# Performance work log

Measured on AMD Instinct MI355X. Metric: run time of the kernel, lower is better.

The kernel has to match this reference:

```python
import math
import jax, jax.numpy as jnp
from jax import lax

D_MODEL = 1024
BATCH = 8
SEQ = 2048
DEPTH = 4

BRANCH_WIDTH = 512
N_BRANCH = 3
EPS = 1e-6
NEG_BIG = -1e30
HG_HEADS = 4
HG_DIM = 128
HG_CHUNK = 64
AT_HEADS = 4
AT_DIM = 128
IDX_HEADS = 8
IDX_DIM = 64
TOPK_MAX = 256
Q_BLOCK = 128
ROPE_THETA = 10000.0
S5_GROUP = 16
S5_GROUPS = BRANCH_WIDTH // S5_GROUP
S5_STATE = 64

IN_SPLITS = (
    HG_HEADS * HG_DIM, HG_HEADS * HG_DIM, HG_HEADS * HG_DIM, BRANCH_WIDTH,
    AT_HEADS * AT_DIM, AT_DIM, AT_DIM, BRANCH_WIDTH,
    IDX_HEADS * IDX_DIM, IDX_DIM, IDX_HEADS,
    BRANCH_WIDTH, BRANCH_WIDTH,
    N_BRANCH * D_MODEL,
)
N_IN = 4 * BRANCH_WIDTH + (2 * BRANCH_WIDTH + 2 * AT_DIM) + (IDX_HEADS * IDX_DIM + IDX_DIM + IDX_HEADS) + 2 * BRANCH_WIDTH + N_BRANCH * D_MODEL


def rms_norm(x, g):
    x32 = x.astype(jnp.float32)
    r = lax.rsqrt(jnp.mean(x32 * x32, axis=-1, keepdims=True) + EPS)
    return (x32 * r).astype(x.dtype) * g


def rope_tables(positions, dim):
    inv_freq = ROPE_THETA ** (-jnp.arange(0, dim, 2, dtype=jnp.float32) / dim)
    ang = positions.astype(jnp.float32)[..., None] * inv_freq
    return jnp.cos(ang)[:, :, None, :], jnp.sin(ang)[:, :, None, :]


def apply_rope(x, cos, sin):
    half = x.shape[-1] // 2
    x1 = x[..., :half].astype(jnp.float32)
    x2 = x[..., half:].astype(jnp.float32)
    out = jnp.concatenate([x1 * cos - x2 * sin, x2 * cos + x1 * sin], axis=-1)
    return out.astype(x.dtype)


def split_cols(p):
    out = []
    o = 0
    for n in IN_SPLITS:
        out.append(p[..., o:o + n])
        o += n
    return out


def hgrn2_mixer(q, fz, i, lb, onorm_g):
    B, S, W = q.shape
    C = HG_CHUNK
    NC = S // C
    lb = lb.astype(jnp.float32)
    sg = jax.nn.sigmoid(fz.astype(jnp.float32))
    f = lb + (1.0 - lb) * sg
    log_f = jnp.log(jnp.maximum(f, 1e-30))
    k = 1.0 - f

    def to_chunks(a):
        return a.astype(jnp.float32).reshape(B, NC, C, HG_HEADS, HG_DIM).transpose(1, 0, 3, 2, 4)

    tri = jnp.tril(jnp.ones((C, C), dtype=bool))[None, None, :, :, None]

    def step(state, inp):
        qc, kc, vc, lfc = inp
        b = jnp.cumsum(lfc, axis=2)
        o_inter = jnp.einsum('bhtd,bhde->bhte', qc * jnp.exp(b), state)
        diff = b[:, :, :, None, :] - b[:, :, None, :, :]
        decay = jnp.where(tri, jnp.exp(jnp.where(tri, diff, 0.0)), 0.0)
        scores = jnp.einsum('bhtd,bhsd,bhtsd->bhts', qc, kc, decay)
        o_intra = jnp.einsum('bhts,bhse->bhte', scores, vc)
        b_last = b[:, :, -1:, :]
        k_dec = kc * jnp.exp(b_last - b)
        state = jnp.exp(b_last[:, :, 0, :])[..., None] * state + jnp.einsum('bhsd,bhse->bhde', k_dec, vc)
        return state, o_inter + o_intra

    state0 = jnp.zeros((B, HG_HEADS, HG_DIM, HG_DIM), jnp.float32)
    _, o = lax.scan(step, state0, (to_chunks(q), to_chunks(k), to_chunks(i), to_chunks(log_f)))
    o = o.transpose(1, 0, 3, 2, 4).reshape(B, S, HG_HEADS, HG_DIM).astype(q.dtype)
    o = rms_norm(o, onorm_g)
    return o.reshape(B, S, W)


def dsa_mixer(q, k, v, iq, ik, iw, positions, qn_g, kn_g):
    B, S, _ = q.shape
    topk = min(TOPK_MAX, S // 4)
    NB = S // Q_BLOCK
    cos, sin = rope_tables(positions, AT_DIM)
    cos_i, sin_i = rope_tables(positions, IDX_DIM)
    q = apply_rope(rms_norm(q.reshape(B, S, AT_HEADS, AT_DIM), qn_g), cos, sin)
    k = apply_rope(rms_norm(k[:, :, None, :], kn_g), cos, sin)[:, :, 0, :]
    iq = apply_rope(iq.reshape(B, S, IDX_HEADS, IDX_DIM), cos_i, sin_i)
    ik = apply_rope(ik[:, :, None, :], cos_i, sin_i)[:, :, 0, :]
    scale = 1.0 / math.sqrt(AT_DIM)
    key_pos = jnp.arange(S)

    def blocks(a):
        return jnp.moveaxis(a.reshape((B, NB, Q_BLOCK) + a.shape[2:]), 1, 0)

    def one_block(args):
        qb, iqb, iwb, blk = args
        qpos = blk * Q_BLOCK + jnp.arange(Q_BLOCK)
        rel = jax.nn.relu(jnp.einsum('bqhd,bsd->bqhs', iqb, ik).astype(jnp.float32))
        isc = jnp.einsum('bqhs,bqh->bqs', rel, iwb.astype(jnp.float32))
        causal = key_pos[None, :] <= qpos[:, None]
        isc = jnp.where(causal[None], isc, NEG_BIG)
        _, idx = lax.top_k(isc, topk)
        ksel = jax.vmap(lambda kk, ii: kk[ii])(k, idx)
        vsel = jax.vmap(lambda vv, ii: vv[ii])(v, idx)
        logits = jnp.einsum('bqhd,bqkd->bqhk', qb, ksel).astype(jnp.float32) * scale
        valid = idx <= qpos[None, :, None]
        logits = jnp.where(valid[:, :, None, :], logits, NEG_BIG)
        p = jax.nn.softmax(logits, axis=-1).astype(v.dtype)
        return jnp.einsum('bqhk,bqkd->bqhd', p, vsel)

    out = lax.map(one_block, (blocks(q), blocks(iq), blocks(iw), jnp.arange(NB)))
    return jnp.moveaxis(out, 0, 1).reshape(B, S, AT_HEADS * AT_DIM)


def s5_mixer(u, a_re, a_im, log_dt, b_re, b_im, c_re, c_im, d_skip, glu_w, glu_b):
    B, S, W = u.shape
    f32 = jnp.float32
    ug = u.astype(f32).reshape(B, S, S5_GROUPS, S5_GROUP)
    a_re = a_re.astype(f32); a_im = a_im.astype(f32)
    dt = jnp.exp(log_dt.astype(f32))[:, None]
    mag = jnp.exp(a_re * dt)
    ang = a_im * dt
    abar_re = mag * jnp.cos(ang)
    abar_im = mag * jnp.sin(ang)
    nr = abar_re - 1.0
    ni = abar_im
    den = a_re * a_re + a_im * a_im
    fr = (nr * a_re + ni * a_im) / den
    fi = (ni * a_re - nr * a_im) / den
    b_re = b_re.astype(f32); b_im = b_im.astype(f32)
    bbar_re = fr[..., None] * b_re - fi[..., None] * b_im
    bbar_im = fr[..., None] * b_im + fi[..., None] * b_re
    bu_re = jnp.einsum('bsgc,gpc->bsgp', ug, bbar_re)
    bu_im = jnp.einsum('bsgc,gpc->bsgp', ug, bbar_im)
    ar_t = jnp.broadcast_to(abar_re, bu_re.shape)
    ai_t = jnp.broadcast_to(abar_im, bu_re.shape)

    def combine(e1, e2):
        a1r, a1i, b1r, b1i = e1
        a2r, a2i, b2r, b2i = e2
        return (a2r * a1r - a2i * a1i,
                a2r * a1i + a2i * a1r,
                a2r * b1r - a2i * b1i + b2r,
                a2r * b1i + a2i * b1r + b2i)

    _, _, xr, xi = lax.associative_scan(combine, (ar_t, ai_t, bu_re, bu_im), axis=1)
    y = (jnp.einsum('gcp,bsgp->bsgc', c_re.astype(f32), xr)
         - jnp.einsum('gcp,bsgp->bsgc', c_im.astype(f32), xi))
    y = y.reshape(B, S, W) + d_skip.astype(f32) * u.astype(f32)
    y = jax.nn.gelu(y).astype(u.dtype)
    return y * jax.nn.sigmoid(y @ glu_w + glu_b)


def hybrid_layer(x, c, lb, ada_w, ada_b, norm_g, w_in, hg_onorm_g, at_qnorm_g, at_knorm_g,
                 s5_a_re, s5_a_im, s5_log_dt, s5_b_re, s5_b_im, s5_c_re, s5_c_im, s5_d,
                 s5_glu_w, s5_glu_b, w_branch, w_out, positions):
    B, S, D = x.shape
    mod = jax.nn.silu(c) @ ada_w + ada_b
    shift, scale, gate = jnp.split(mod[:, None, :], 3, axis=-1)
    h = rms_norm(x, norm_g) * (1.0 + scale) + shift
    proj = h @ w_in
    (hg_q, hg_f, hg_i, hg_g, at_q, at_k, at_v, at_g,
     ix_q, ix_k, ix_w, s5_u, s5_g, merge_g) = split_cols(proj)
    ya = hgrn2_mixer(hg_q, hg_f, hg_i, lb, hg_onorm_g) * jax.nn.silu(hg_g)
    yb = dsa_mixer(at_q, at_k, at_v, ix_q, ix_k, ix_w, positions, at_qnorm_g, at_knorm_g) * jax.nn.silu(at_g)
    yc = s5_mixer(s5_u, s5_a_re, s5_a_im, s5_log_dt, s5_b_re, s5_b_im, s5_c_re, s5_c_im,
                  s5_d, s5_glu_w, s5_glu_b) * jax.nn.silu(s5_g)
    ys = jnp.stack([ya, yb, yc], axis=2)
    yd = jnp.einsum('bsnw,nwd->bsnd', ys, w_branch)
    gates = jax.nn.sigmoid(merge_g).reshape(B, S, N_BRANCH, D)
    merged = jnp.einsum('bsnd,bsnd->bsd', gates, yd)
    return x + gate * (merged @ w_out)


def setup_inputs(seed: int = 0) -> dict:
    key = jax.random.key(seed)
    ks = jax.random.split(key, 26)
    f32 = jnp.float32
    L, D, W, G, P = DEPTH, D_MODEL, BRANCH_WIDTH, S5_GROUPS, S5_STATE
    nrm = lambda k, shape, s: jax.random.normal(k, shape, f32) * s
    x = nrm(ks[0], (BATCH, SEQ, D), 1.0)
    c = nrm(ks[1], (BATCH, D), 1.0)
    offsets = jax.random.randint(ks[2], (BATCH, 1), 0, 1024, dtype=jnp.int32)
    positions = (offsets + jnp.arange(SEQ, dtype=jnp.int32)[None, :]).astype(jnp.int32)
    n_idx = jnp.arange(P, dtype=f32)
    return {
        "x": x,
        "c": c,
        "positions": positions,
        "ada_w": nrm(ks[3], (L, D, 3 * D), 0.5 * D ** -0.5),
        "ada_b": nrm(ks[4], (L, 3 * D), 0.02),
        "norm_g": 1.0 + nrm(ks[5], (L, D), 0.01),
        "w_in": nrm(ks[6], (L, D, N_IN), D ** -0.5),
        "hg_lb_logits": nrm(ks[7], (L, HG_HEADS * HG_DIM), 0.1),
        "hg_onorm_g": 1.0 + nrm(ks[8], (L, HG_DIM), 0.01),
        "at_qnorm_g": 1.0 + nrm(ks[9], (L, AT_DIM), 0.01),
        "at_knorm_g": 1.0 + nrm(ks[10], (L, AT_DIM), 0.01),
        "s5_a_re": -0.5 + nrm(ks[11], (L, G, P), 0.01),
        "s5_a_im": math.pi * n_idx[None, None, :] + nrm(ks[12], (L, G, P), 0.01),
        "s5_log_dt": jax.random.uniform(ks[13], (L, G), f32, math.log(1e-3), math.log(1e-1)),
        "s5_b_re": nrm(ks[14], (L, G, P, S5_GROUP), (2.0 * S5_GROUP) ** -0.5),
        "s5_b_im": nrm(ks[15], (L, G, P, S5_GROUP), (2.0 * S5_GROUP) ** -0.5),
        "s5_c_re": nrm(ks[16], (L, G, S5_GROUP, P), (2.0 * P) ** -0.5),
        "s5_c_im": nrm(ks[17], (L, G, S5_GROUP, P), (2.0 * P) ** -0.5),
        "s5_d": nrm(ks[18], (L, W), 1.0),
        "s5_glu_w": nrm(ks[19], (L, W, W), W ** -0.5),
        "s5_glu_b": nrm(ks[20], (L, W), 0.02),
        "w_branch": nrm(ks[21], (L, N_BRANCH, W, D), W ** -0.5),
        "w_out": nrm(ks[22], (L, D, D), D ** -0.5),
    }


def reference(x, c, positions, ada_w, ada_b, norm_g, w_in, hg_lb_logits, hg_onorm_g,
              at_qnorm_g, at_knorm_g, s5_a_re, s5_a_im, s5_log_dt, s5_b_re, s5_b_im,
              s5_c_re, s5_c_im, s5_d, s5_glu_w, s5_glu_b, w_branch, w_out):
    p = jax.nn.softmax(hg_lb_logits.astype(jnp.float32), axis=0)
    lb_all = jnp.cumsum(p, axis=0) - p[0:1]
    for l in range(DEPTH):
        x = hybrid_layer(x, c, lb_all[l], ada_w[l], ada_b[l], norm_g[l], w_in[l], hg_onorm_g[l],
                         at_qnorm_g[l], at_knorm_g[l], s5_a_re[l], s5_a_im[l], s5_log_dt[l],
                         s5_b_re[l], s5_b_im[l], s5_c_re[l], s5_c_im[l], s5_d[l],
                         s5_glu_w[l], s5_glu_b[l], w_branch[l], w_out[l], positions)
    return x
```

## Files before the change

kernel.hip:

```cpp
#include <hip/hip_runtime.h>
#include <hip/hip_cooperative_groups.h>
#include <hip/hip_fp16.h>
#include <cstdio>
namespace cg = cooperative_groups;

constexpr int D = 1024, NB = 8, S = 2048, T = NB * S, NL = 4, W = 512, NIN = 8008, NPK = 8192;
constexpr int C_S5U = 3912, C_MG = 4936;
constexpr float EPS = 1e-6f;
constexpr int LDS_BYTES = 135168;
#define LAS __attribute__((address_space(3)))
typedef _Float16 h8 __attribute__((ext_vector_type(8)));
typedef _Float16 h2 __attribute__((ext_vector_type(2)));
typedef float f32x4 __attribute__((ext_vector_type(4)));
typedef unsigned u32x4 __attribute__((ext_vector_type(4)));

struct Params {
    const float *x, *c; const int* pos;
    const float *ada_w, *ada_b, *norm_g, *w_in, *lb_logits, *onorm_g, *qn_g, *kn_g;
    const float *a_re, *a_im, *log_dt, *b_re, *b_im, *c_re, *c_im, *s5_d, *glu_w, *glu_b, *w_branch, *w_out;
    float* out;
    float *mod, *lb, *abar, *bbar, *ropeA, *ropeI;
    __half *win16, *wb16, *wo16, *wglu16;
    __half *h16, *q16, *v16, *hgg16, *atq16, *atk16, *atv16, *atg16, *ixq16, *ixk16, *s5u16, *s5g16, *mg16, *ys, *ypre16, *merged16;
    float *lf32, *ixw32, *mp32; unsigned* dbg; unsigned* mask; unsigned* xbar; __half *kf16, *vf16, *ikf16; __half* stT16; float* dec32; float *pw, *sg, *e32; __half *kmat16, *hs16, *gs16, *x16;
// ... 428 lines not shown
    const float* xin; float* out; const float* gate;
    __device__ __forceinline__ void operator()(f32x4 (&acc)[2][2][4][2], const pg::Unit& u, int wr, int wc, int fr, int fq) const {
        size_t row0 = (size_t)u.pm * 256 + wr * 64 + fr; const int c0 = u.pn * 256 + wc * 32 + 4 * fq;
        asm volatile("" : "+v"(row0));
        const int b = (u.pm * 256) / S;
        f32x4 gv[2][2];
#pragma unroll
        for (int bj = 0; bj < 2; ++bj)
#pragma unroll
            for (int n = 0; n < 2; ++n) gv[bj][n] = *(const f32x4*)(gate + (size_t)b * 3072 + c0 + bj * 128 + n * 16);
#pragma unroll
        for (int am = 0; am < 4; ++am) {
            f32x4 xv[2][2][2];
#pragma unroll
            for (int mm = 0; mm < 2; ++mm)
#pragma unroll
                for (int bj = 0; bj < 2; ++bj)
#pragma unroll
                    for (int n = 0; n < 2; ++n) xv[mm][bj][n] = *(const f32x4*)(xin + (row0 + (am >> 1) * 128 + ((am & 1) * 2 + mm) * 16) * D + c0 + bj * 128 + n * 16);
#pragma unroll
            for (int mm = 0; mm < 2; ++mm)
#pragma unroll
                for (int bj = 0; bj < 2; ++bj)
#pragma unroll
                    for (int n = 0; n < 2; ++n)
                        *(f32x4*)(out + (row0 + (am >> 1) * 128 + ((am & 1) * 2 + mm) * 16) * D + c0 + bj * 128 + n * 16) = xv[mm][bj][n] + gv[bj][n] * acc[am >> 1][bj][(am & 1) * 2 + mm][n];
        }
    }
};
constexpr float QSCALE = 0.08838834764831845f * 1.4426950408889634f;
__device__ void phase_fix(const Params& p, int l, float* lds) {
    {
        __half* tl = (__half*)lds;
        const int tid = tidx();
        for (int tile = blockIdx.x; tile < T / 64; tile += gridDim.x) {
            const int t0 = tile * 64, b = t0 / S, s0 = t0 % S;
            __syncthreads();
            for (int i = tid; i < 64 * 64; i += 512) { const int tt = i >> 6, e2 = (i & 63) * 2; *(h2*)(tl + tt * 130 + e2) = *(const h2*)(p.atv16 + (size_t)(t0 + tt) * 128 + e2); }
            __syncthreads();
#pragma unroll
            for (int rep = 0; rep < 2; ++rep) {
                const int ch = tid + 512 * rep;
                const int ln = ch & 63, s2 = (ch >> 6) & 1, et = (ch >> 7) & 3, ktl = ch >> 9, colv = ln & 31, hf = ln >> 5;
                h8 v;
#pragma unroll
                for (int j = 0; j < 8; ++j) v[j] = __builtin_bit_cast(_Float16, tl[(ktl * 32 + 16 * s2 + 8 * (j >> 2) + 4 * hf + (j & 3)) * 130 + 32 * et + colv]);
                *(h8*)(p.vf16 + ((((size_t)(b * 64 + (s0 >> 5) + ktl) * 4 + et) * 2 + s2) * 64 + ln) * 8) = v;
            }
        }
        __syncthreads();
    }
    const int w = tidx() >> 6, lane = tidx() & 63;
    __half* wl = (__half*)lds + w * 192;
    for (int t = blockIdx.x * 8 + w; t < T; t += gridDim.x * 8) {
        const int b = t / S, s = t % S, kt = s >> 5, colk = s & 31;
        const float cA = p.ropeA[((size_t)t * 64 + lane) * 2], sA = p.ropeA[((size_t)t * 64 + lane) * 2 + 1];
        for (int hh = 0; hh < 5; ++hh) {
            __half* q = hh < 4 ? p.atq16 + (size_t)t * W + hh * 128 : p.atk16 + (size_t)t * 128;
            const float* g = hh < 4 ? p.qn_g + l * 128 : p.kn_g + l * 128;
            const float x1 = __half2float(q[lane]), x2 = __half2float(q[64 + lane]);
            const float ss = wave_sum(x1 * x1 + x2 * x2);
            const float r = rsqrtf(ss * (1.f / 128.f) + EPS) * (hh < 4 ? QSCALE : 1.f);
            const float a = x1 * r * g[lane], b2 = x2 * r * g[64 + lane];
            const __half o1 = __float2half(a * cA - b2 * sA), o2 = __float2half(b2 * cA + a * sA);
            if (hh < 4) { q[lane] = o1; q[64 + lane] = o2; } else { wl[lane] = o1; wl[64 + lane] = o2; }
        }
        if (lane < 32) {
            const __half* q = p.ixk16 + (size_t)t * 64;
            const float cI = p.ropeI[((size_t)t * 32 + lane) * 2], sI = p.ropeI[((size_t)t * 32 + lane) * 2 + 1];
            const float x1 = __half2float(q[lane]), x2 = __half2float(q[32 + lane]);
            wl[128 + lane] = __float2half(x1 * cI - x2 * sI); wl[160 + lane] = __float2half(x2 * cI + x1 * sI);
        }
        for (int i = 0; i < 4; ++i) {
            const int idx = lane + 64 * i, hh = idx >> 5, j = idx & 31;
            __half* q = p.ixq16 + (size_t)t * W + hh * 64;
            const float cI = p.ropeI[((size_t)t * 32 + j) * 2], sI = p.ropeI[((size_t)t * 32 + j) * 2 + 1];
            const float x1 = __half2float(q[j]), x2 = __half2float(q[32 + j]);
            q[j] = __float2half(x1 * cI - x2 * sI); q[32 + j] = __float2half(x2 * cI + x1 * sI);
        }
        lds_fence();
        if (lane < 16) {
            const h8 v = *(const h8*)(wl + lane * 8);
            *(h8*)(p.kf16 + ((((size_t)(b * 64 + kt) * 8 + (lane >> 1)) * 64) + (lane & 1) * 32 + colk) * 8) = v;
        } else if (lane < 24) {
            const int c2 = lane - 16;
            const h8 v = *(const h8*)(wl + 128 + c2 * 8);
            *(h8*)(p.ikf16 + ((((size_t)(b * 64 + kt) * 4 + (c2 >> 1)) * 64) + (c2 & 1) * 32 + colk) * 8) = v;
        }
        lds_fence();
    }
}

__device__ __forceinline__ unsigned f2key(float f) { const unsigned u = __float_as_uint(f); return (u & 0x80000000u) ? ~u : (u | 0x80000000u); }
typedef float f32x16 __attribute__((ext_vector_type(16)));
typedef _Float16 h4 __attribute__((ext_vector_type(4)));
__device__ void dsa_select(const Params& p, int b, int q0, float* lds) {
    const int tid = tidx(), w = tid >> 6, lane = tid & 63, half = lane >> 5, col = lane & 31;
    float* sc = lds;
    {
        const int wq = w & 3, par = w >> 2;
        const int blk = col >> 2, wi = col & 3, ql = 2 * (blk & 1) + (blk >> 2), head = 4 * ((blk >> 1) & 1) + wi;
        const __half* qrow = p.ixq16 + (size_t)(b * S + q0 + wq * 4 + ql) * W + head * 64 + 8 * half;
        h8 af[4];
#pragma unroll
        for (int ks = 0; ks < 4; ++ks) af[ks] = *(const h8*)(qrow + 16 * ks);
        const int qa = wq * 4 + 2 * half;
        float iw0[8], iw1[8];
#pragma unroll
        for (int hh = 0; hh < 8; ++hh) { iw0[hh] = p.ixw32[(size_t)(b * S + q0 + qa) * 8 + hh]; iw1[hh] = p.ixw32[(size_t)(b * S + q0 + qa + 1) * 8 + hh]; }
        const int ntiles = (q0 + 15) / 32 + 1;
        const __half* ikb = p.ikf16 + (size_t)b * 64 * 4 * 512 + lane * 8;
        h8 bc[4];
        if (par < ntiles) {
#pragma unroll
            for (int ks = 0; ks < 4; ++ks) bc[ks] = *(const h8*)(ikb + ((size_t)par * 4 + ks) * 512);
        }
        for (int kt = par; kt < ntiles; kt += 2) {
            const int key = kt * 32 + col;
            const int ktn = kt + 2 < ntiles ? kt + 2 : kt;
            h8 bn[4];
#pragma unroll
            for (int ks = 0; ks < 4; ++ks) bn[ks] = *(const h8*)(ikb + ((size_t)ktn * 4 + ks) * 512);
            f32x16 acc;
#pragma unroll
            for (int r = 0; r < 16; ++r) acc[r] = 0.f;
#pragma unroll
            for (int ks = 0; ks < 4; ++ks) acc = __builtin_amdgcn_mfma_f32_32x32x16_f16(af[ks], bc[ks], acc, 0, 0, 0);
            float s0 = 0.f, s1 = 0.f;
#pragma unroll
            for (int r = 0; r < 8; ++r) { s0 += fmaxf(acc[r], 0.f) * iw0[r]; s1 += fmaxf(acc[8 + r], 0.f) * iw1[r]; }
            sc[qa * 2048 + key] = key <= q0 + qa ? s0 : -INFINITY;
            sc[(qa + 1) * 2048 + key] = key <= q0 + qa + 1 ? s1 : -INFINITY;
// ... 406 lines not shown
    for (int r = 0; r < 16; ++r) o[r] = 0.f;
#pragma unroll
    for (int st = 0; st < 2; ++st) {
        if (st <= tt) {
#pragma unroll
            for (int s2 = 0; s2 < 2; ++s2) {
                const __half* vp = VT + (et * 32 + col) * HG_VS + st * 32 + 16 * s2 + 4 * half;
                const h4 v0 = *(const h4*)vp, v1 = *(const h4*)(vp + 8);
                const h8 vf = {v0[0], v0[1], v0[2], v0[3], v1[0], v1[1], v1[2], v1[3]};
                o = __builtin_amdgcn_mfma_f32_32x32x16_f16(vf, pb[st][s2], o, 0, 0, 0);
            }
        }
    }
    {
#pragma unroll
        for (int ks = 0; ks < 8; ++ks) o = __builtin_amdgcn_mfma_f32_32x32x16_f16(sf[ks], *(const h8*)(QI + (tt * 32 + col) * HG_QS + 16 * ks + 8 * half), o, 0, 0, 0);
    }
    float ss = 0.f;
#pragma unroll
    for (int r = 0; r < 16; ++r) ss += o[r] * o[r];
    ss += __shfl_xor(ss, 32);
    if (half == 0) part[et * 64 + tt * 32 + col] = ss;
    BAR_LDS();
    const int tk = tt * 32 + col;
    const float tot = part[tk] + part[64 + tk] + part[128 + tk] + part[192 + tk];
    const float rs = rsqrtf(tot * (1.f / 128.f) + EPS);
    const float* on = p.onorm_g + l * 128;
#pragma unroll
    for (int r4 = 0; r4 < 4; ++r4) {
        const int e0 = et * 32 + 8 * r4 + 4 * half;
        const f32x4 nv = *(const f32x4*)(on + e0);
        h4 ov;
#pragma unroll
        for (int j = 0; j < 4; ++j) ov[j] = (_Float16)(o[4 * r4 + j] * rs * nv[j] * (float)gv[r4][j]);
        *(h4*)(p.ys + ob + e0) = ov;
    }
}

constexpr int S5_UP = 1032;
__device__ void s5_pow_table(const Params& p) {
    const size_t gtid = (size_t)blockIdx.x * 512 + tidx(), nth = (size_t)gridDim.x * 512;
    for (size_t i = gtid; i < (size_t)NL * 32 * 64 * 65; i += nth) {
        const int tau = (int)(i % 65); const size_t lgp = i / 65; const int lg = (int)(lgp / 64);
        const double dt = exp((double)p.log_dt[lg]);
        const double are = p.a_re[lgp], aim = p.a_im[lgp];
        const double mag = exp(are * dt * tau), ang = aim * dt * tau;
        p.pw[i * 2] = (float)(mag * cos(ang)); p.pw[i * 2 + 1] = (float)(mag * sin(ang));
    }
    for (size_t i = gtid; i < (size_t)NL * 32; i += nth) {
        const float sgv = exp2f(rintf(-p.log_dt[i] * 1.4426950408889634f));
        p.sg[i * 2] = sgv; p.sg[i * 2 + 1] = 1.f / sgv;
    }
}
__device__ void s5_build_tables(const Params& p, int l, float* lds) {
    const size_t gtid = (size_t)blockIdx.x * 512 + tidx(), nth = (size_t)gridDim.x * 512;
    {
        float* Cr = lds; float* Ci = Cr + 16 * 65; float* Br = Ci + 16 * 65; float* Bi = Br + 64 * 17; float* Wr = Bi + 64 * 17; float* Wi = Wr + 16 * 64;
        const int tid = tidx();
        for (int item = blockIdx.x; item < 128; item += gridDim.x) {
            const int g = item >> 2, lq = item & 3; const size_t lg = (size_t)l * 32 + g;
            __syncthreads();
            for (int i = tid; i < 1024; i += 512) {
                const int c = i >> 6, s = i & 63; Cr[c * 65 + s] = p.c_re[(lg * 16 + c) * 64 + s]; Ci[c * 65 + s] = p.c_im[(lg * 16 + c) * 64 + s];
                const int s2 = i >> 4, cp = i & 15; Br[s2 * 17 + cp] = p.bbar[((lg * 64 + s2) * 16 + cp) * 2]; Bi[s2 * 17 + cp] = p.bbar[((lg * 64 + s2) * 16 + cp) * 2 + 1];
                const int ll = i >> 6; Wr[ll * 64 + s] = p.pw[((lg * 64 + s) * 65 + lq * 16 + ll) * 2]; Wi[ll * 64 + s] = p.pw[((lg * 64 + s) * 65 + lq * 16 + ll) * 2 + 1];
            }
            __syncthreads();
            const float sgv = p.sg[lg * 2];
#pragma unroll 1
            for (int k = 0; k < 8; ++k) {
                const int o = tid + 512 * k, cp = o & 15, c = (o >> 4) & 15, ll = o >> 8;
                float acc = 0.f;
#pragma unroll 8
                for (int s = 0; s < 64; ++s) {
                    const float cr = Cr[c * 65 + s], ci = Ci[c * 65 + s], wr = Wr[ll * 64 + s], wi = Wi[ll * 64 + s];
                    acc += (cr * wr - ci * wi) * Br[s * 17 + cp] - (cr * wi + ci * wr) * Bi[s * 17 + cp];
                }
                p.kmat16[(((size_t)g * 64 + lq * 16 + ll) * 16 + c) * 16 + cp] = __float2half(acc * sgv);
            }
        }
        __syncthreads();
    }
    for (size_t i8 = gtid; i8 < (size_t)32 * 128 * 1024 / 8; i8 += nth) {
        const size_t i = i8 * 8;
        const int cp0 = (int)(i & 15), sig = (int)((i >> 4) & 63), n = (int)((i >> 10) & 127), g = (int)(i >> 17);
        const size_t lg = (size_t)l * 32 + g; const int s = n & 63;
        const float wr = p.pw[((lg * 64 + s) * 65 + 63 - sig) * 2], wi = p.pw[((lg * 64 + s) * 65 + 63 - sig) * 2 + 1], sgv = p.sg[lg * 2];
        const float* bb = p.bbar + ((lg * 64 + s) * 16 + cp0) * 2;
        h8 o;
#pragma unroll
        for (int j = 0; j < 8; ++j) { const float br = bb[2 * j], bi = bb[2 * j + 1]; o[j] = (_Float16)((n < 64 ? wr * br - wi * bi : wr * bi + wi * br) * sgv); }
        *(h8*)(p.hs16 + i) = o;
    }
    for (size_t i8 = gtid; i8 < (size_t)32 * 1024 * 128 / 8; i8 += nth) {
        const size_t i = i8 * 8;
        const int n0 = (int)(i & 127), c = (int)((i >> 7) & 15), tau = (int)((i >> 11) & 63), g = (int)(i >> 17);
        const size_t lg = (size_t)l * 32 + g; const int s0 = n0 & 63;
        h8 o;
#pragma unroll
        for (int j = 0; j < 8; ++j) {
            const int s = s0 + j;
            const float cr = p.c_re[(lg * 16 + c) * 64 + s], ci = p.c_im[(lg * 16 + c) * 64 + s];
            const float wr = p.pw[((lg * 64 + s) * 65 + tau + 1) * 2], wi = p.pw[((lg * 64 + s) * 65 + tau + 1) * 2 + 1];
            o[j] = (_Float16)(n0 < 64 ? cr * wr - ci * wi : -(cr * wi + ci * wr));
        }
        *(h8*)(p.gs16 + i) = o;
    }
}
__device__ __forceinline__ void s5_load_u(const Params& p, int g, int b, int tid, __half* U) {
#pragma unroll
    for (int i = 0; i < 4; ++i) {
        const int idx = tid + 512 * i, ch = idx >> 6, sig = idx & 63;
        const h8* src = (const h8*)(p.s5u16 + (size_t)(b * S + ch * 64 + sig) * W + g * 16);
        const h8 a = src[0], c2 = src[1];
        *(h8*)(U + ch * S5_UP + sig * 16) = a; *(h8*)(U + ch * S5_UP + sig * 16 + 8) = c2;
    }
}
__device__ void s5_pass1(const Params& p, int g, int b, float* lds) {
    const int tid = tidx(), w = tid >> 6, lane = tid & 63, half = lane >> 5, col = lane & 31;
    __half* U = (__half*)lds;
    float* part = (float*)(U + 32 * S5_UP);
    __syncthreads();
    s5_load_u(p, g, b, tid, U);
    __syncthreads();
    const int nt = w & 3, sh = w >> 2;
    const __half* hp = p.hs16 + ((size_t)g * 128 + nt * 32 + col) * 1024 + 8 * half;
    const __half* up = U + col * S5_UP + 8 * half;
    f32x16 acc;
#pragma unroll
    for (int r = 0; r < 16; ++r) acc[r] = 0.f;
#pragma unroll 8
    for (int sig = sh * 32; sig < sh * 32 + 32; ++sig) acc = __builtin_amdgcn_mfma_f32_32x32x16_f16(*(const h8*)(hp + sig * 16), *(const h8*)(up + sig * 16), acc, 0, 0, 0);
    if (sh == 1) {
#pragma unroll
        for (int r = 0; r < 16; ++r) part[(nt * 16 + r) * 64 + lane] = acc[r];
    }
    __syncthreads();
    if (sh == 0) {
        float* ep = p.e32 + (((size_t)g * 8 + b) * 32 + col) * 128 + nt * 32 + 4 * half;
#pragma unroll
        for (int r4 = 0; r4 < 4; ++r4) {
            f32x4 o;
#pragma unroll
            for (int j = 0; j < 4; ++j) o[j] = acc[4 * r4 + j] + part[(nt * 16 + 4 * r4 + j) * 64 + lane];
            *(f32x4*)(ep + 8 * r4) = o;
        }
    }
}
__device__ void s5_scan(const Params& p, int l) {
    const int t = tidx();
    if (t < 256 || t >= 320) return;
    for (int gt = blockIdx.x * 64 + (t - 256); gt < 32 * 8 * 64; gt += gridDim.x * 64) {
    const int s = gt & 63, b = (gt >> 6) & 7, g = gt >> 9;
    const size_t lg = (size_t)l * 32 + g;
    const float ar = p.pw[((lg * 64 + s) * 65 + 64) * 2], ai = p.pw[((lg * 64 + s) * 65 + 64) * 2 + 1];
    float xr = 0.f, xi = 0.f;
    for (int c = 0; c < 32; ++c) {
        const size_t base = (((size_t)g * 8 + b) * 32 + c) * 128;
        p.x16[base + s] = __float2half(xr); p.x16[base + 64 + s] = __float2half(xi);
        const float er = p.e32[base + s], ei = p.e32[base + 64 + s];
        const float nr = ar * xr - ai * xi + er, ni = ar * xi + ai * xr + ei;
        xr = nr; xi = ni;
    }
    }
}
__device__ void s5_pass3(const Params& p, int l, int g, int b, float* lds) {
    const int tid = tidx(), w = tid >> 6, lane = tid & 63, half = lane >> 5, col = lane & 31;
    __half* U = (__half*)lds;
    __half* KM = U + 32 * S5_UP;
    __syncthreads();
    s5_load_u(p, g, b, tid, U);
    for (int i = tid; i < 64 * 256 / 8; i += 512) *(h8*)(KM + i * 8) = *(const h8*)(p.kmat16 + (size_t)g * 64 * 256 + i * 8);
    __syncthreads();
    h8 xb[8];
    {
        const __half* xp = p.x16 + (((size_t)g * 8 + b) * 32 + col) * 128 + 8 * half;
#pragma unroll
        for (int ks = 0; ks < 8; ++ks) xb[ks] = *(const h8*)(xp + 16 * ks);
    }
    const float isg = p.sg[((size_t)l * 32 + g) * 2 + 1];
    const __half* up = U + col * S5_UP + 8 * half;
    const int cch = col & 15, tl = col >> 4;
#pragma unroll 1
    for (int rt = w; rt < 32; rt += 8) {
        f32x16 acc;
#pragma unroll
        for (int r = 0; r < 16; ++r) acc[r] = 0.f;
        const int tau = 2 * rt + tl;
#pragma unroll 2
        for (int sig = 0; sig <= 2 * rt + 1; ++sig) {
            const int lag = tau - sig;
            h8 a;
            if (lag >= 0) a = *(const h8*)(KM + (lag * 16 + cch) * 16 + 8 * half);
            else {
#pragma unroll
                for (int j = 0; j < 8; ++j) a[j] = (_Float16)0.f;
            }
            acc = __builtin_amdgcn_mfma_f32_32x32x16_f16(a, *(const h8*)(up + sig * 16), acc, 0, 0, 0);
        }
        const __half* gp = p.gs16 + ((size_t)g * 1024 + 2 * rt * 16 + col) * 128 + 8 * half;
#pragma unroll
        for (int ks = 0; ks < 8; ++ks) acc = __builtin_amdgcn_mfma_f32_32x32x16_f16(*(const h8*)(gp + 16 * ks), xb[ks], acc, 0, 0, 0);
#pragma unroll
        for (int r4 = 0; r4 < 4; ++r4) {
            const int tloc = r4 >> 1, c0 = 8 * (r4 & 1) + 4 * half;
            const int tk = 2 * rt + tloc;
            const h4 uv = *(const h4*)(U + col * S5_UP + tk * 16 + c0);
            const f32x4 dv = *(const f32x4*)(p.s5_d + l * W + g * 16 + c0);
            h4 ov;
#pragma unroll
            for (int j = 0; j < 4; ++j) ov[j] = (_Float16)gelu_tanh_f(acc[4 * r4 + j] * isg + dv[j] * (float)uv[j]);
            *(h4*)(p.ypre16 + (size_t)(b * S + col * 64 + tk) * W + g * 16 + c0) = ov;
        }
    }
}

__device__ void phase_mix1(const Params& p, int l, float* lds) {
    const int c = blockIdx.x, G = gridDim.x;
    phase_fix(p, l, lds);
    for (int u = c; u < 256; u += G) s5_pass1(p, u >> 3, u & 7, lds);
#pragma unroll 1
    for (int u = c; u < 1024; u += G) {
        HgIn cur; const int bh = u >> 5;
        hg_issue_loads(p, (bh >> 2) * S + (u & 31) * 64, bh & 3, tidx(), false, cur);
        hg_pass1(p, u, lds, cur);
    }
    __syncthreads();
}
__device__ void phase_mix2(const Params& p, int l, float* lds) {
    const int c = blockIdx.x, G = gridDim.x;
    s5_scan(p, l);
    hg_scan(p);
    __syncthreads();
    for (int cb = c; cb < 256; cb += G) {
        const int b = cb >> 5, cc = cb & 31, k = cc & 15;
#pragma unroll 1
        for (int i = 0; i < 4; ++i) {
            const int j = cc < 16 ? (i == 0 ? k : (i == 1 ? 80 + k : (i == 2 ? 111 - k : 112 + k)))
                                  : (i == 0 ? 16 + k : (i == 1 ? 47 - k : (i == 2 ? 48 + k : 79 - k)));
            dsa_select(p, b, j * 16, lds);
        }
    }
}
__device__ void phase_mix3(const Params& p, int l, float* lds) {
    for (int c = blockIdx.x; c < 256; c += gridDim.x) {
        const int b = c >> 5, cc = c & 31;
#pragma unroll 1
        for (int k = 0; k < 2; ++k) dsa_attend_block(p, b, k ? 63 - cc : cc, lds);
    }
    for (int u = blockIdx.x; u < 256; u += gridDim.x) s5_pass3(p, l, u >> 3, u & 7, lds);
#pragma unroll 1
    for (int u = blockIdx.x; u < 1024; u += gridDim.x) {
        HgIn cur; const int bh = u >> 5;
        hg_issue_loads(p, (bh >> 2) * S + (u & 31) * 64, bh & 3, tidx(), true, cur);
        hg_pass3(p, l, u, lds, cur);
    }
    __syncthreads();
}

#define XB_TMO      128
#define XB_XCNT(j)  (256  + 64 * (j))
#define XB_XSUB(j)  (1280 + 64 * (j))
#define XB_XGEN(j)  (2304 + 64 * (j))
#define XB_TOP      3328
#define XB_TOPGEN   3392
#define XCD_BAR_WORDS 3456
#define XB_SPIN_CAP (1u << 22)
__device__ __forceinline__ unsigned xb_ld(unsigned* p)              { return __hip_atomic_load(p, __ATOMIC_RELAXED, __HIP_MEMORY_SCOPE_AGENT); }
__device__ __forceinline__ unsigned xb_add(unsigned* p, unsigned v) { return __hip_atomic_fetch_add(p, v, __ATOMIC_RELAXED, __HIP_MEMORY_SCOPE_AGENT); }
__device__ __forceinline__ unsigned xb_xcc_id() { return (unsigned)__builtin_amdgcn_s_getreg((3 << 11) | 20) & 0xFu; }
#define XB_SPIN(cond, bar) do { unsigned _sp = 0; while (cond) { __builtin_amdgcn_s_sleep(1); \
    if ((++_sp & 255u) == 0u) { if (xb_ld(&(bar)[XB_TMO])) break; if (_sp > XB_SPIN_CAP) { atomicAdd(&(bar)[XB_TMO], 1u); break; } } } } while (0)
struct XcdBarrier { unsigned* bar; unsigned x; volatile LAS unsigned* st; };
// ... 9 lines not shown
        sum = 0u; cnt = 0u; mine = 0u;
#pragma unroll
        for (unsigned j = 0; j < 16; ++j) { const unsigned c = xb_ld(&bar[XB_XCNT(j)]); sum += c; cnt += (c > 0u) ? 1u : 0u; mine = (j == x) ? c : mine; }
        if (sum == G) break;
        __builtin_amdgcn_s_sleep(1);
        if ((++sp & 255u) == 0u) { if (xb_ld(&bar[XB_TMO])) break; if (sp > XB_SPIN_CAP) { atomicAdd(&bar[XB_TMO], 1u); break; } }
    }
    nloc = mine > 0u ? mine : 1u; nx = cnt > 0u ? cnt : 1u;
}
__device__ __forceinline__ void xcd_barrier(const XcdBarrier& b) {
    asm volatile("s_waitcnt vmcnt(0)" ::: "memory");
    __syncthreads();
    if (threadIdx.x == 0) {
        unsigned* bar = b.bar;
        __builtin_amdgcn_s_waitcnt(0);
        unsigned nloc = b.st[0], nx = b.st[1];
        if (nloc == 0u) { xcd_barrier_complete(bar, b.x, nloc, nx); b.st[0] = nloc; b.st[1] = nx; }
        const unsigned old = xb_add(&bar[XB_XSUB(b.x)], 1u);
        const unsigned gen = old / nloc;
        if (old + 1u == (gen + 1u) * nloc) {
            __builtin_amdgcn_fence(__ATOMIC_RELEASE, "agent");
            asm volatile("s_waitcnt vmcnt(0)" ::: "memory");
            const unsigned og = xb_add(&bar[XB_TOP], 1u);
            const unsigned tg = og / nx;
            if (og + 1u == (tg + 1u) * nx) xb_add(&bar[XB_TOPGEN], 1u);
            else XB_SPIN(xb_ld(&bar[XB_TOPGEN]) == tg, bar);
            __builtin_amdgcn_fence(__ATOMIC_ACQUIRE, "agent");
            xb_add(&bar[XB_XGEN(b.x)], 1u);
            asm volatile("s_waitcnt vmcnt(0)" ::: "memory");
        } else {
            XB_SPIN(xb_ld(&bar[XB_XGEN(b.x)]) == gen, bar);
            __builtin_amdgcn_fence(__ATOMIC_ACQUIRE, "agent");
            asm volatile("s_waitcnt vmcnt(0)" ::: "memory");
        }
    }
    __syncthreads();
}

typedef const __attribute__((address_space(4))) Params* KParams;
#define PHASE_PARAMS() KParams _kp = (KParams)__builtin_amdgcn_kernarg_segment_ptr(); asm volatile("" : "+s"(_kp)); const Params& p = *(const Params*)_kp
__global__ void __launch_bounds__(512, 2) mega(Params p_unused) {
    extern __shared__ __attribute__((aligned(16))) float lds[];
    LAS unsigned char* ldsb = (LAS unsigned char*)lds;
    cg::grid_group grid = cg::this_grid();
    const int G = gridDim.x, c = blockIdx.x;
    __shared__ uint4 xb_words;
    if (threadIdx.x == 0) xb_words = make_uint4(0u, 0u, 0u, 0u);
    __syncthreads();
    XcdBarrier xbar;
    { PHASE_PARAMS(); xbar = xcd_barrier_post(p.xbar, (volatile LAS unsigned*)&xb_words); }
    { PHASE_PARAMS(); phase0(p); s5_pow_table(p); }
    grid.sync();
    for (int l = 0; l < NL; ++l) {
        { PHASE_PARAMS(); conv_layer(p, l, lds); phase_h(p, l); s5_build_tables(p, l, lds); }
        xcd_barrier(xbar);
        {
            PHASE_PARAMS();
            SchedPlain sc{(const char*)p.h16, (const char*)p.win16, 64, 32, G, c, D};
            EpiProj ep{p.q16, p.v16, p.hgg16, p.atq16, p.atk16, p.atv16, p.atg16, p.ixq16, p.ixk16, p.s5u16, p.s5g16, p.mg16, p.lf32, p.ixw32, p.lb + l * 512};
            pg::gemm_phase(ldsb, D, sc, ep);
        }
        xcd_barrier(xbar);
        { PHASE_PARAMS(); phase_mix1(p, l, lds); }
        xcd_barrier(xbar);
        { PHASE_PARAMS(); phase_mix2(p, l, lds); }
        xcd_barrier(xbar);
        { PHASE_PARAMS(); phase_mix3(p, l, lds); }
        xcd_barrier(xbar);
        {
            PHASE_PARAMS();
            SchedPlain sc{(const char*)p.ypre16, (const char*)p.wglu16, 64, 2, G, c, W};
            EpiGlu ep{p.ypre16, p.s5g16, p.glu_b + l * W, p.ys + (size_t)2 * T * W, nullptr};
            pg::gemm_phase(ldsb, W, sc, ep);
        }
        xcd_barrier(xbar);
        {
            PHASE_PARAMS();
            SchedMerge sc{(const char*)p.ys, (const char*)p.wb16, G, c};
            EpiMerge ep{(const unsigned char*)p.mg16, p.merged16};
            pg::gemm_phase(ldsb, W, sc, ep);
        }
        xcd_barrier(xbar);
        {
            PHASE_PARAMS();
            SchedPlain sc{(const char*)p.merged16, (const char*)p.wo16, 64, 4, G, c, D};
            EpiOut ep{l == 0 ? p.x : p.out, p.out, p.mod + (size_t)l * NB * 3072 + 2 * D};
            pg::gemm_phase(ldsb, D, sc, ep);
        }
        xcd_barrier(xbar);
    }
}

extern "C" void kernel_launch(void* const* d_in, const int* in_sizes, int n_in,
                              void* d_out, int out_size, void* d_ws, size_t ws_size,
                              hipStream_t stream) {
    static int grid_blocks = 0;
    if (!grid_blocks) {
        int dev = 0, cus = 0, per_cu = 0;
        (void)hipGetDevice(&dev);
        (void)hipDeviceGetAttribute(&cus, hipDeviceAttributeMultiprocessorCount, dev);
        (void)hipFuncSetAttribute((const void*)mega, hipFuncAttributeMaxDynamicSharedMemorySize, LDS_BYTES);
        (void)hipOccupancyMaxActiveBlocksPerMultiprocessor(&per_cu, mega, 512, LDS_BYTES);
        if (per_cu > 1) per_cu = 1;
        grid_blocks = cus * per_cu;
    }
    Params p{};
    const float* const* in = (const float* const*)d_in;
    p.x = in[0]; p.c = in[1]; p.pos = (const int*)d_in[2];
    p.ada_w = in[3]; p.ada_b = in[4]; p.norm_g = in[5]; p.w_in = in[6]; p.lb_logits = in[7]; p.onorm_g = in[8]; p.qn_g = in[9]; p.kn_g = in[10];
    p.a_re = in[11]; p.a_im = in[12]; p.log_dt = in[13]; p.b_re = in[14]; p.b_im = in[15]; p.c_re = in[16]; p.c_im = in[17]; p.s5_d = in[18];
    p.glu_w = in[19]; p.glu_b = in[20]; p.w_branch = in[21]; p.w_out = in[22];
    p.out = (float*)d_out;
    char* ws = (char*)d_ws; size_t off = 0;
    auto take = [&](size_t bytes) { char* q = ws + off; off += (bytes + 255) & ~(size_t)255; return q; };
    const size_t TW2 = (size_t)T * W * 2;
    p.mod = (float*)take((size_t)NL * NB * 3072 * 4);
    p.lb = (float*)take((size_t)NL * 512 * 4);
    p.abar = (float*)take((size_t)NL * 32 * 64 * 2 * 4);
    p.bbar = (float*)take((size_t)NL * 32 * 64 * 16 * 2 * 4);
    p.ropeA = (float*)take((size_t)T * 64 * 2 * 4);
    p.ropeI = (float*)take((size_t)T * 32 * 2 * 4);
    p.win16 = (__half*)take((size_t)NPK * D * 2);
    p.wb16 = (__half*)take((size_t)3 * D * W * 2);
    p.wo16 = (__half*)take((size_t)D * D * 2);
    p.wglu16 = (__half*)take((size_t)W * W * 2);
    p.h16 = (__half*)take((size_t)T * D * 2);       p.merged16 = p.h16; p.stT16 = p.h16;
    p.q16 = (__half*)take(TW2);                     p.mp32 = (float*)p.q16;
    p.lf32 = (float*)take((size_t)T * W * 4);
    p.v16 = (__half*)take(TW2);
    p.hgg16 = (__half*)take(TW2);
    p.atq16 = (__half*)take(TW2);
    p.atk16 = (__half*)take((size_t)T * 128 * 2);
    p.atv16 = (__half*)take((size_t)T * 128 * 2);
    p.atg16 = (__half*)take(TW2);
    p.ixq16 = (__half*)take(TW2);
    p.ixk16 = (__half*)take((size_t)T * 64 * 2);
    p.ixw32 = (float*)take((size_t)T * 8 * 4);
    p.s5u16 = (__half*)take(TW2);
    p.s5g16 = (__half*)take(TW2);
    p.mg16 = (__half*)take((size_t)T * 3072 * 2);
    p.ys = (__half*)take(3 * TW2);
    p.ypre16 = (__half*)take(TW2);
    p.dbg = (unsigned*)take(256);
    p.xbar = (unsigned*)take((size_t)XCD_BAR_WORDS * 4);
    p.pw = (float*)take((size_t)NL * 32 * 64 * 65 * 2 * 4);
    p.sg = (float*)take((size_t)NL * 32 * 2 * 4);
    p.kmat16 = (__half*)take((size_t)32 * 64 * 256 * 2);
    p.hs16 = (__half*)take((size_t)32 * 128 * 1024 * 2);
    p.gs16 = (__half*)take((size_t)32 * 1024 * 128 * 2);
    p.e32 = (float*)take((size_t)32 * 8 * 32 * 128 * 4);
    p.x16 = (__half*)take((size_t)32 * 8 * 32 * 128 * 2);
    p.dec32 = (float*)take((size_t)1024 * 128 * 4);
    p.mask = (unsigned*)take((size_t)T * 64 * 4);
    p.kf16 = (__half*)take((size_t)T * 128 * 2);
    p.vf16 = (__half*)take((size_t)T * 128 * 2);
    p.ikf16 = (__half*)take((size_t)T * 64 * 2);
    if (off > ws_size) { fprintf(stderr, "workspace too small: need %zu have %zu\n", off, ws_size); return; }
    (void)hipMemsetAsync(p.xbar, 0, (size_t)XCD_BAR_WORDS * 4, stream);
    (void)hipMemsetAsync(p.mod, 0, (size_t)NL * NB * 3072 * 4, stream);
    void* args[] = {&p};
    hipError_t e = hipLaunchCooperativeKernel((void*)mega, dim3(grid_blocks), dim3(512), args, LDS_BYTES, stream);
    if (e != hipSuccess) fprintf(stderr, "cooperative launch failed: %s (grid %d)\n", hipGetErrorString(e), grid_blocks);
}
```

Before: 3.640 ms.

## Prebuild next layer's S5 tables during GLU GEMM phase with double buffering

The per-layer S5 table build (kmat, hs, gs) now happens for the next layer inside the GLU GEMM phase, on blocks with index 128 and above, which the GLU GEMM is expected to leave idle. The tables are double-buffered by layer parity, so this work no longer sits in the phase before the input projection. The build is reorganised to stage all 65 power lags in LDS and write hs/gs from LDS instead of gathering from global memory. The QK-norm/rope pass is also restructured to batch the loads and interleave the five wave reductions. In exchange the table buffers take twice the memory, and the GLU phase gets longer if fewer than 128 blocks are free.

```diff
diff --git a/kernel.hip b/kernel.hip
--- a/kernel.hip
+++ b/kernel.hip
@@ -504,32 +504,44 @@
     }
     const int w = tidx() >> 6, lane = tidx() & 63;
     __half* wl = (__half*)lds + w * 192;
+    const float gq0 = p.qn_g[l * 128 + lane], gq1 = p.qn_g[l * 128 + 64 + lane], gk0 = p.kn_g[l * 128 + lane], gk1 = p.kn_g[l * 128 + 64 + lane];
+#pragma unroll 1
     for (int t = blockIdx.x * 8 + w; t < T; t += gridDim.x * 8) {
         const int b = t / S, s = t % S, kt = s >> 5, colk = s & 31;
-        const float cA = p.ropeA[((size_t)t * 64 + lane) * 2], sA = p.ropeA[((size_t)t * 64 + lane) * 2 + 1];
+        __half* qrow = p.atq16 + (size_t)t * W; const __half* krow = p.atk16 + (size_t)t * 128;
+        __half* iqrow = p.ixq16 + (size_t)t * W; const __half* ikrow = p.ixk16 + (size_t)t * 64;
+        float x1[5], x2[5];
+#pragma unroll
+        for (int hh = 0; hh < 4; ++hh) { x1[hh] = __half2float(qrow[hh * 128 + lane]); x2[hh] = __half2float(qrow[hh * 128 + 64 + lane]); }
+        x1[4] = __half2float(krow[lane]); x2[4] = __half2float(krow[64 + lane]);
+        const float2 csA = *(const float2*)(p.ropeA + ((size_t)t * 64 + lane) * 2);
+        const float2 csI = *(const float2*)(p.ropeI + ((size_t)t * 32 + (lane & 31)) * 2);
+        float y1[4], y2[4];
+#pragma unroll
+        for (int i = 0; i < 4; ++i) { const int hh = (lane >> 5) + 2 * i; y1[i] = __half2float(iqrow[hh * 64 + (lane & 31)]); y2[i] = __half2float(iqrow[hh * 64 + 32 + (lane & 31)]); }
+        float z1 = 0.f, z2 = 0.f;
+        if (lane < 32) { z1 = __half2float(ikrow[lane]); z2 = __half2float(ikrow[32 + lane]); }
+        float ss[5];
+#pragma unroll
+        for (int hh = 0; hh < 5; ++hh) ss[hh] = x1[hh] * x1[hh] + x2[hh] * x2[hh];
+#pragma unroll
+        for (int o = 32; o > 0; o >>= 1) {
+#pragma unroll
+            for (int hh = 0; hh < 5; ++hh) ss[hh] += __shfl_xor(ss[hh], o);
+        }
+#pragma unroll
         for (int hh = 0; hh < 5; ++hh) {
-            __half* q = hh < 4 ? p.atq16 + (size_t)t * W + hh * 128 : p.atk16 + (size_t)t * 128;
-            const float* g = hh < 4 ? p.qn_g + l * 128 : p.kn_g + l * 128;
-            const float x1 = __half2float(q[lane]), x2 = __half2float(q[64 + lane]);
-            const float ss = wave_sum(x1 * x1 + x2 * x2);
-            const float r = rsqrtf(ss * (1.f / 128.f) + EPS) * (hh < 4 ? QSCALE : 1.f);
-            const float a = x1 * r * g[lane], b2 = x2 * r * g[64 + lane];
-            const __half o1 = __float2half(a * cA - b2 * sA), o2 = __float2half(b2 * cA + a * sA);
-            if (hh < 4) { q[lane] = o1; q[64 + lane] = o2; } else { wl[lane] = o1; wl[64 + lane] = o2; }
-        }
-        if (lane < 32) {
-            const __half* q = p.ixk16 + (size_t)t * 64;
-            const float cI = p.ropeI[((size_t)t * 32 + lane) * 2], sI = p.ropeI[((size_t)t * 32 + lane) * 2 + 1];
-            const float x1 = __half2float(q[lane]), x2 = __half2float(q[32 + lane]);
-            wl[128 + lane] = __float2half(x1 * cI - x2 * sI); wl[160 + lane] = __float2half(x2 * cI + x1 * sI);
-        }
+            const float r = rsqrtf(ss[hh] * (1.f / 128.f) + EPS) * (hh < 4 ? QSCALE : 1.f);
+            const float a = x1[hh] * r * (hh < 4 ? gq0 : gk0), b2 = x2[hh] * r * (hh < 4 ? gq1 : gk1);
+            const __half o1 = __float2half(a * csA.x - b2 * csA.y), o2 = __float2half(b2 * csA.x + a * csA.y);
+            if (hh < 4) { qrow[hh * 128 + lane] = o1; qrow[hh * 128 + 64 + lane] = o2; } else { wl[lane] = o1; wl[64 + lane] = o2; }
+        }
+#pragma unroll
         for (int i = 0; i < 4; ++i) {
-            const int idx = lane + 64 * i, hh = idx >> 5, j = idx & 31;
-            __half* q = p.ixq16 + (size_t)t * W + hh * 64;
-            const float cI = p.ropeI[((size_t)t * 32 + j) * 2], sI = p.ropeI[((size_t)t * 32 + j) * 2 + 1];
-            const float x1 = __half2float(q[j]), x2 = __half2float(q[32 + j]);
-            q[j] = __float2half(x1 * cI - x2 * sI); q[32 + j] = __float2half(x2 * cI + x1 * sI);
-        }
+            const int hh = (lane >> 5) + 2 * i;
+            iqrow[hh * 64 + (lane & 31)] = __float2half(y1[i] * csI.x - y2[i] * csI.y); iqrow[hh * 64 + 32 + (lane & 31)] = __float2half(y2[i] * csI.x + y1[i] * csI.y);
+        }
+        if (lane < 32) { wl[128 + lane] = __float2half(z1 * csI.x - z2 * csI.y); wl[160 + lane] = __float2half(z2 * csI.x + z1 * csI.y); }
         lds_fence();
         if (lane < 16) {
             const h8 v = *(const h8*)(wl + lane * 8);
@@ -1042,60 +1054,54 @@
         p.sg[i * 2] = sgv; p.sg[i * 2 + 1] = 1.f / sgv;
     }
 }
-__device__ void s5_build_tables(const Params& p, int l, float* lds) {
-    const size_t gtid = (size_t)blockIdx.x * 512 + tidx(), nth = (size_t)gridDim.x * 512;
-    {
-        float* Cr = lds; float* Ci = Cr + 16 * 65; float* Br = Ci + 16 * 65; float* Bi = Br + 64 * 17; float* Wr = Bi + 64 * 17; float* Wi = Wr + 16 * 64;
-        const int tid = tidx();
-        for (int item = blockIdx.x; item < 128; item += gridDim.x) {
-            const int g = item >> 2, lq = item & 3; const size_t lg = (size_t)l * 32 + g;
-            __syncthreads();
-            for (int i = tid; i < 1024; i += 512) {
-                const int c = i >> 6, s = i & 63; Cr[c * 65 + s] = p.c_re[(lg * 16 + c) * 64 + s]; Ci[c * 65 + s] = p.c_im[(lg * 16 + c) * 64 + s];
-                const int s2 = i >> 4, cp = i & 15; Br[s2 * 17 + cp] = p.bbar[((lg * 64 + s2) * 16 + cp) * 2]; Bi[s2 * 17 + cp] = p.bbar[((lg * 64 + s2) * 16 + cp) * 2 + 1];
-                const int ll = i >> 6; Wr[ll * 64 + s] = p.pw[((lg * 64 + s) * 65 + lq * 16 + ll) * 2]; Wi[ll * 64 + s] = p.pw[((lg * 64 + s) * 65 + lq * 16 + ll) * 2 + 1];
+constexpr size_t S5_KM_SZ = (size_t)32 * 64 * 256, S5_HG_SZ = (size_t)32 * 128 * 1024;
+__device__ void s5_build_tables(const Params& p, int l, float* lds, int part, int nparts) {
+    float* Cr = lds; float* Ci = Cr + 16 * 65; float* Br = Ci + 16 * 65; float* Bi = Br + 64 * 17; float* Wr = Bi + 64 * 17; float* Wi = Wr + 65 * 64;
+    const int tid = tidx();
+    __half* kmat16 = p.kmat16 + (size_t)(l & 1) * S5_KM_SZ; __half* hs16 = p.hs16 + (size_t)(l & 1) * S5_HG_SZ; __half* gs16 = p.gs16 + (size_t)(l & 1) * S5_HG_SZ;
+    for (int item = part; item < 128; item += nparts) {
+        const int g = item >> 2, q4 = item & 3; const size_t lg = (size_t)l * 32 + g;
+        __syncthreads();
+        for (int i = tid; i < 1024; i += 512) {
+            const int c = i >> 6, s = i & 63; Cr[c * 65 + s] = p.c_re[(lg * 16 + c) * 64 + s]; Ci[c * 65 + s] = p.c_im[(lg * 16 + c) * 64 + s];
+            const int s2 = i >> 4, cp = i & 15; Br[s2 * 17 + cp] = p.bbar[((lg * 64 + s2) * 16 + cp) * 2]; Bi[s2 * 17 + cp] = p.bbar[((lg * 64 + s2) * 16 + cp) * 2 + 1];
+        }
+        for (int i = tid; i < 64 * 65; i += 512) { const int s = i / 65, lag = i - 65 * s; Wr[lag * 64 + s] = p.pw[((lg * 64 + s) * 65 + lag) * 2]; Wi[lag * 64 + s] = p.pw[((lg * 64 + s) * 65 + lag) * 2 + 1]; }
+        __syncthreads();
+        const float sgv = p.sg[lg * 2];
+#pragma unroll 1
+        for (int k = 0; k < 8; ++k) {
+            const int o = tid + 512 * k, cp = o & 15, c = (o >> 4) & 15, lag = q4 * 16 + (o >> 8);
+            float acc = 0.f;
+#pragma unroll 8
+            for (int s = 0; s < 64; ++s) {
+                const float cr = Cr[c * 65 + s], ci = Ci[c * 65 + s], wr = Wr[lag * 64 + s], wi = Wi[lag * 64 + s];
+                acc += (cr * wr - ci * wi) * Br[s * 17 + cp] - (cr * wi + ci * wr) * Bi[s * 17 + cp];
             }
-            __syncthreads();
-            const float sgv = p.sg[lg * 2];
+            kmat16[(((size_t)g * 64 + lag) * 16 + c) * 16 + cp] = __float2half(acc * sgv);
+        }
 #pragma unroll 1
-            for (int k = 0; k < 8; ++k) {
-                const int o = tid + 512 * k, cp = o & 15, c = (o >> 4) & 15, ll = o >> 8;
-                float acc = 0.f;
-#pragma unroll 8
-                for (int s = 0; s < 64; ++s) {
-                    const float cr = Cr[c * 65 + s], ci = Ci[c * 65 + s], wr = Wr[ll * 64 + s], wi = Wi[ll * 64 + s];
-                    acc += (cr * wr - ci * wi) * Br[s * 17 + cp] - (cr * wi + ci * wr) * Bi[s * 17 + cp];
-                }
-                p.kmat16[(((size_t)g * 64 + lq * 16 + ll) * 16 + c) * 16 + cp] = __float2half(acc * sgv);
+        for (int k = 0; k < 8; ++k) {
+            const int ch = tid + 512 * k, cp0 = (ch & 1) * 8, sig = (ch >> 1) & 63, n = q4 * 32 + (ch >> 7), s = n & 63;
+            const float wr = Wr[(63 - sig) * 64 + s], wi = Wi[(63 - sig) * 64 + s];
+            h8 o;
+#pragma unroll
+            for (int j = 0; j < 8; ++j) { const float br = Br[s * 17 + cp0 + j], bi = Bi[s * 17 + cp0 + j]; o[j] = (_Float16)((n < 64 ? wr * br - wi * bi : wr * bi + wi * br) * sgv); }
+            *(h8*)(hs16 + ((size_t)g * 128 + n) * 1024 + sig * 16 + cp0) = o;
+        }
+#pragma unroll 1
+        for (int k = 0; k < 8; ++k) {
+            const int ch = tid + 512 * k, n0 = (ch & 15) * 8, c = (ch >> 4) & 15, tau = q4 * 16 + (ch >> 8), s0 = n0 & 63;
+            h8 o;
+#pragma unroll
+            for (int j = 0; j < 8; ++j) {
+                const float cr = Cr[c * 65 + s0 + j], ci = Ci[c * 65 + s0 + j], wr = Wr[(tau + 1) * 64 + s0 + j], wi = Wi[(tau + 1) * 64 + s0 + j];
+                o[j] = (_Float16)(n0 < 64 ? cr * wr - ci * wi : -(cr * wi + ci * wr));
             }
-        }
-        __syncthreads();
-    }
-    for (size_t i8 = gtid; i8 < (size_t)32 * 128 * 1024 / 8; i8 += nth) {
-        const size_t i = i8 * 8;
-        const int cp0 = (int)(i & 15), sig = (int)((i >> 4) & 63), n = (int)((i >> 10) & 127), g = (int)(i >> 17);
-        const size_t lg = (size_t)l * 32 + g; const int s = n & 63;
-        const float wr = p.pw[((lg * 64 + s) * 65 + 63 - sig) * 2], wi = p.pw[((lg * 64 + s) * 65 + 63 - sig) * 2 + 1], sgv = p.sg[lg * 2];
-        const float* bb = p.bbar + ((lg * 64 + s) * 16 + cp0) * 2;
-        h8 o;
-#pragma unroll
-        for (int j = 0; j < 8; ++j) { const float br = bb[2 * j], bi = bb[2 * j + 1]; o[j] = (_Float16)((n < 64 ? wr * br - wi * bi : wr * bi + wi * br) * sgv); }
-        *(h8*)(p.hs16 + i) = o;
-    }
-    for (size_t i8 = gtid; i8 < (size_t)32 * 1024 * 128 / 8; i8 += nth) {
-        const size_t i = i8 * 8;
-        const int n0 = (int)(i & 127), c = (int)((i >> 7) & 15), tau = (int)((i >> 11) & 63), g = (int)(i >> 17);
-        const size_t lg = (size_t)l * 32 + g; const int s0 = n0 & 63;
-        h8 o;
-#pragma unroll
-        for (int j = 0; j < 8; ++j) {
-            const int s = s0 + j;
-            const float cr = p.c_re[(lg * 16 + c) * 64 + s], ci = p.c_im[(lg * 16 + c) * 64 + s];
-            const float wr = p.pw[((lg * 64 + s) * 65 + tau + 1) * 2], wi = p.pw[((lg * 64 + s) * 65 + tau + 1) * 2 + 1];
-            o[j] = (_Float16)(n0 < 64 ? cr * wr - ci * wi : -(cr * wi + ci * wr));
-        }
-        *(h8*)(p.gs16 + i) = o;
-    }
+            *(h8*)(gs16 + ((size_t)g * 1024 + tau * 16 + c) * 128 + n0) = o;
+        }
+    }
+    __syncthreads();
 }
 __device__ __forceinline__ void s5_load_u(const Params& p, int g, int b, int tid, __half* U) {
 #pragma unroll
@@ -1106,7 +1112,7 @@
         *(h8*)(U + ch * S5_UP + sig * 16) = a; *(h8*)(U + ch * S5_UP + sig * 16 + 8) = c2;
     }
 }
-__device__ void s5_pass1(const Params& p, int g, int b, float* lds) {
+__device__ void s5_pass1(const Params& p, int l, int g, int b, float* lds) {
     const int tid = tidx(), w = tid >> 6, lane = tid & 63, half = lane >> 5, col = lane & 31;
     __half* U = (__half*)lds;
     float* part = (float*)(U + 32 * S5_UP);
@@ -1114,7 +1120,7 @@
     s5_load_u(p, g, b, tid, U);
     __syncthreads();
     const int nt = w & 3, sh = w >> 2;
-    const __half* hp = p.hs16 + ((size_t)g * 128 + nt * 32 + col) * 1024 + 8 * half;
+    const __half* hp = p.hs16 + (size_t)(l & 1) * S5_HG_SZ + ((size_t)g * 128 + nt * 32 + col) * 1024 + 8 * half;
     const __half* up = U + col * S5_UP + 8 * half;
     f32x16 acc;
 #pragma unroll
@@ -1160,7 +1166,7 @@
     __half* KM = U + 32 * S5_UP;
     __syncthreads();
     s5_load_u(p, g, b, tid, U);
-    for (int i = tid; i < 64 * 256 / 8; i += 512) *(h8*)(KM + i * 8) = *(const h8*)(p.kmat16 + (size_t)g * 64 * 256 + i * 8);
+    for (int i = tid; i < 64 * 256 / 8; i += 512) *(h8*)(KM + i * 8) = *(const h8*)(p.kmat16 + (size_t)(l & 1) * S5_KM_SZ + (size_t)g * 64 * 256 + i * 8);
     __syncthreads();
     h8 xb[8];
     {
@@ -1188,7 +1194,7 @@
             }
             acc = __builtin_amdgcn_mfma_f32_32x32x16_f16(a, *(const h8*)(up + sig * 16), acc, 0, 0, 0);
         }
-        const __half* gp = p.gs16 + ((size_t)g * 1024 + 2 * rt * 16 + col) * 128 + 8 * half;
+        const __half* gp = p.gs16 + (size_t)(l & 1) * S5_HG_SZ + ((size_t)g * 1024 + 2 * rt * 16 + col) * 128 + 8 * half;
 #pragma unroll
         for (int ks = 0; ks < 8; ++ks) acc = __builtin_amdgcn_mfma_f32_32x32x16_f16(*(const h8*)(gp + 16 * ks), xb[ks], acc, 0, 0, 0);
 #pragma unroll
@@ -1208,7 +1214,7 @@
 __device__ void phase_mix1(const Params& p, int l, float* lds) {
     const int c = blockIdx.x, G = gridDim.x;
     phase_fix(p, l, lds);
-    for (int u = c; u < 256; u += G) s5_pass1(p, u >> 3, u & 7, lds);
+    for (int u = c; u < 256; u += G) s5_pass1(p, l, u >> 3, u & 7, lds);
 #pragma unroll 1
     for (int u = c; u < 1024; u += G) {
         HgIn cur; const int bh = u >> 5;
@@ -1324,7 +1330,7 @@
     { PHASE_PARAMS(); phase0(p); s5_pow_table(p); }
     grid.sync();
     for (int l = 0; l < NL; ++l) {
-        { PHASE_PARAMS(); conv_layer(p, l, lds); phase_h(p, l); s5_build_tables(p, l, lds); }
+        { PHASE_PARAMS(); conv_layer(p, l, lds); phase_h(p, l); if (l == 0) s5_build_tables(p, 0, lds, c, G); }
         xcd_barrier(xbar);
         {
             PHASE_PARAMS();
@@ -1344,6 +1350,7 @@
             SchedPlain sc{(const char*)p.ypre16, (const char*)p.wglu16, 64, 2, G, c, W};
             EpiGlu ep{p.ypre16, p.s5g16, p.glu_b + l * W, p.ys + (size_t)2 * T * W, nullptr};
             pg::gemm_phase(ldsb, W, sc, ep);
+            if (c >= 128 && l + 1 < NL) s5_build_tables(p, l + 1, lds, c - 128, G - 128);
         }
         xcd_barrier(xbar);
         {
@@ -1417,9 +1424,9 @@
     p.xbar = (unsigned*)take((size_t)XCD_BAR_WORDS * 4);
     p.pw = (float*)take((size_t)NL * 32 * 64 * 65 * 2 * 4);
     p.sg = (float*)take((size_t)NL * 32 * 2 * 4);
-    p.kmat16 = (__half*)take((size_t)32 * 64 * 256 * 2);
-    p.hs16 = (__half*)take((size_t)32 * 128 * 1024 * 2);
-    p.gs16 = (__half*)take((size_t)32 * 1024 * 128 * 2);
+    p.kmat16 = (__half*)take((size_t)2 * 32 * 64 * 256 * 2);
+    p.hs16 = (__half*)take((size_t)2 * 32 * 128 * 1024 * 2);
+    p.gs16 = (__half*)take((size_t)2 * 32 * 1024 * 128 * 2);
     p.e32 = (float*)take((size_t)32 * 8 * 32 * 128 * 4);
     p.x16 = (__half*)take((size_t)32 * 8 * 32 * 128 * 2);
     p.dec32 = (float*)take((size_t)1024 * 128 * 4);
```

Measured after the change: 3.507 ms. 1.04x faster.
